# Kernel optimization log

Measured on AMD Instinct MI355X. Metric: run time of the kernel, lower is better.

Reference implementation:

```python
"""One hybrid decoder layer (Hymba-style parallel head groups, DeepNorm post-LN).

Inputs: x (BATCH, SEQ, D_MODEL) float32 plus per-layer parameters stacked on a leading DEPTH axis.
Output: (BATCH, SEQ, D_MODEL).

Per layer:
  proj = x @ w_in + b_in   (single combined projection; columns partitioned among head groups)
  group A: LongNet-style dilated causal attention, mixture over (window, dilation) in
           {(128,1),(512,4),(2048,16)}; each pattern uses keys at distances 0, d, 2d, ..., window,
           gathered by stride; per-head outputs combined with weights = softmax denominators
  group B: causal sliding-window (128) grouped-query attention with learned per-head sinks
  both groups: rotary positions (theta 10000, full head dim) on q/k; per-group RMSNorm;
  concatenation over groups -> w_out
  x <- LayerNorm(alpha * x + mixer(x));  x <- LayerNorm(alpha * x + SwiGLU(x))
"""
import math
import jax, jax.numpy as jnp
from jax import lax
import numpy as np

D_MODEL = 2048
BATCH = 1
SEQ = 16384
DEPTH = 1

MIX_WIDTH = D_MODEL
A_HEAD_DIM = 128
A_WIDTH = MIX_WIDTH // 2
A_HEADS = A_WIDTH // A_HEAD_DIM
A_PATTERNS = ((128, 1), (512, 4), (2048, 16))
B_HEAD_DIM = 64
B_WIDTH = MIX_WIDTH - A_WIDTH
B_HEADS = B_WIDTH // B_HEAD_DIM
B_KV_HEADS = 2
B_GROUP = B_HEADS // B_KV_HEADS
B_KV_WIDTH = B_KV_HEADS * B_HEAD_DIM
B_WINDOW = 128
IN_WIDTH = 3 * A_WIDTH + B_WIDTH + 2 * B_KV_WIDTH
FF_MULTIPLE = 256
D_FF = ((8 * D_MODEL + 3 * FF_MULTIPLE - 1) // (3 * FF_MULTIPLE)) * FF_MULTIPLE
BLOCK = 128
ROPE_THETA = 10000.0
ALPHA = (2 * DEPTH) ** 0.25
BETA = (8 * DEPTH) ** -0.25
LN_EPS = 1e-5
RMS_EPS = 1e-6


def layer_norm(x, g, b):
    xf = x.astype(jnp.float32)
    mu = xf.mean(-1, keepdims=True)
    var = jnp.square(xf - mu).mean(-1, keepdims=True)
    return ((xf - mu) * lax.rsqrt(var + LN_EPS) * g + b).astype(x.dtype)


def rms_norm(x, g):
    xf = x.astype(jnp.float32)
    return xf * lax.rsqrt(jnp.square(xf).mean(-1, keepdims=True) + RMS_EPS) * g


def rope(x, pos):
    half = x.shape[-1] // 2
    inv_freq = ROPE_THETA ** (-jnp.arange(half, dtype=jnp.float32) / half)
    ang = pos.astype(jnp.float32)[:, None] * inv_freq[None, :]
    cos = jnp.cos(ang)[None, :, None, :]
    sin = jnp.sin(ang)[None, :, None, :]
    x1 = x[..., :half].astype(jnp.float32)
    x2 = x[..., half:].astype(jnp.float32)
    return jnp.concatenate([x1 * cos - x2 * sin, x2 * cos + x1 * sin], axis=-1).astype(x.dtype)


def banded_attention(q, k, v, max_dist):
    """Causal banded attention in blocks of BLOCK queries.
    q (N, L, KV, G, D); k, v (N, L, KV, D); L a multiple of BLOCK; max_dist <= BLOCK.
    Query at m attends keys at m - max_dist .. m. Returns (o, mx, l):
    o (N, L, KV, G, D) normalised by its own denominator, row max mx and denominator l (N, L, KV, G), f32."""
    N, L, KV, G, D = q.shape
    nb = L // BLOCK
    qb = (q * (1.0 / math.sqrt(D))).reshape(N, nb, BLOCK, KV, G, D)

    def with_prev(t):
        t = t.reshape(N, nb, BLOCK, KV, D)
        prev = jnp.pad(t, ((0, 0), (1, 0), (0, 0), (0, 0), (0, 0)))[:, :-1]
        return jnp.concatenate([prev, t], axis=2)

    kk = with_prev(k)
    vv = with_prev(v)
    s = jnp.einsum('nbqkgd,nbskd->nbkgqs', qb, kk, preferred_element_type=jnp.float32)
    qi = jnp.arange(BLOCK)[:, None]
    kj = jnp.arange(2 * BLOCK)[None, :]
    dist = qi + BLOCK - kj
    band = (dist >= 0) & (dist <= max_dist)
    key_pos = jnp.arange(nb)[:, None] * BLOCK + jnp.arange(2 * BLOCK)[None, :] - BLOCK
    valid = band[None, :, :] & (key_pos >= 0)[:, None, :]
    s = jnp.where(valid[None, :, None, None], s, -jnp.inf)
    mx = s.max(-1)
    p = jnp.exp(s - mx[..., None])
    l = p.sum(-1)
    o = jnp.einsum('nbkgqs,nbskd->nbqkgd', p, vv.astype(jnp.float32))
    mx = jnp.moveaxis(mx, -1, 2)
    l = jnp.moveaxis(l, -1, 2)
    o = o / l[..., None]
    return (o.reshape(N, L, KV, G, D), mx.reshape(N, L, KV, G), l.reshape(N, L, KV, G))


def dilated_mixture_attention(q, k, v):
    """LongNet mixture of dilations, causal. q, k, v (B, S, H, D) -> (B, S, H, D) f32.
    Pattern (w, d): keys at distances 0, d, ..., w from the query, gathered by stride d
    (position t = m*d + r lives in residue class r at index m), then a band of w/d+1 keys."""
    B, S, H, D = q.shape
    outs, maxes, dens = [], [], []
    for window, dil in A_PATTERNS:
        L = S // dil
        Lp = -(-L // BLOCK) * BLOCK

        def stride_gather(t):
            t = jnp.swapaxes(t.reshape(B, L, dil, H, D), 1, 2).reshape(B * dil, L, H, D)
            return jnp.pad(t, ((0, 0), (0, Lp - L), (0, 0), (0, 0)))

        def unstride(t):
            t = t[:, :L, :, 0]
            t = t.reshape((B, dil, L) + t.shape[2:])
            return jnp.swapaxes(t, 1, 2).reshape((B, S) + t.shape[3:])

        o, mx, l = banded_attention(stride_gather(q)[:, :, :, None], stride_gather(k),
                                    stride_gather(v), window // dil)
        outs.append(unstride(o))
        maxes.append(unstride(mx))
        dens.append(unstride(l))
    o = jnp.stack(outs)
    mx = jnp.stack(maxes)
    l = jnp.stack(dens)
    w = l * jnp.exp(mx - mx.max(0))
    return (w[..., None] * o).sum(0) / w.sum(0)[..., None]


def sink_window_attention(q, k, v, sinks):
    """Sliding-window GQA with per-head sinks. q (B,S,KV,G,D), k,v (B,S,KV,D), sinks (KV*G,)."""
    o, mx, l = banded_attention(q, k, v, B_WINDOW - 1)
    sink = sinks.astype(jnp.float32).reshape(B_KV_HEADS, B_GROUP)
    m_all = jnp.maximum(mx, sink)
    num = l * jnp.exp(mx - m_all)
    return o * (num / (num + jnp.exp(sink - m_all)))[..., None]


def token_mixer(x, w_in, b_in, sinks, g_mix_a, g_mix_b, w_out):
    B, S, _ = x.shape
    pos = jnp.arange(S)
    proj = jnp.einsum('bsd,de->bse', x, w_in) + b_in
    cuts = [A_WIDTH, 2 * A_WIDTH, 3 * A_WIDTH, 3 * A_WIDTH + B_WIDTH, 3 * A_WIDTH + B_WIDTH + B_KV_WIDTH]
    qa, ka, va, qb, kb, vb = jnp.split(proj, cuts, axis=-1)
    qa = rope(qa.reshape(B, S, A_HEADS, A_HEAD_DIM), pos)
    ka = rope(ka.reshape(B, S, A_HEADS, A_HEAD_DIM), pos)
    va = va.reshape(B, S, A_HEADS, A_HEAD_DIM)
    ya = dilated_mixture_attention(qa, ka, va).reshape(B, S, A_WIDTH)
    qb = rope(qb.reshape(B, S, B_HEADS, B_HEAD_DIM), pos).reshape(B, S, B_KV_HEADS, B_GROUP, B_HEAD_DIM)
    kb = rope(kb.reshape(B, S, B_KV_HEADS, B_HEAD_DIM), pos)
    vb = vb.reshape(B, S, B_KV_HEADS, B_HEAD_DIM)
    yb = sink_window_attention(qb, kb, vb, sinks).reshape(B, S, B_WIDTH)
    y = jnp.concatenate([rms_norm(ya, g_mix_a), rms_norm(yb, g_mix_b)], axis=-1).astype(x.dtype)
    return jnp.einsum('bse,ed->bsd', y, w_out)


def swiglu(x, w_up, w_down):
    gate, up = jnp.split(jnp.einsum('bsd,df->bsf', x, w_up), 2, axis=-1)
    return jnp.einsum('bsf,fd->bsd', jax.nn.silu(gate) * up, w_down)


def setup_inputs(seed: int = 0) -> dict:
    key = jax.random.key(seed)
    ks = jax.random.split(key, 14)
    f32 = jnp.float32
    x = jax.random.normal(ks[0], (BATCH, SEQ, D_MODEL), f32)
    col_scale = jnp.asarray(np.concatenate([
        np.ones(2 * A_WIDTH, np.float32), np.full(A_WIDTH, BETA, np.float32),
        np.ones(B_WIDTH + B_KV_WIDTH, np.float32), np.full(B_KV_WIDTH, BETA, np.float32)]))
    w_in = jax.random.normal(ks[1], (DEPTH, D_MODEL, IN_WIDTH), f32) * (D_MODEL ** -0.5) * col_scale
    b_in = 0.02 * jax.random.normal(ks[2], (DEPTH, IN_WIDTH), f32)
    sinks = 0.5 * jax.random.normal(ks[3], (DEPTH, B_HEADS), f32)
    g_mix_a = 1.0 + 0.02 * jax.random.normal(ks[4], (DEPTH, A_WIDTH), f32)
    g_mix_b = 1.0 + 0.02 * jax.random.normal(ks[5], (DEPTH, B_WIDTH), f32)
    w_out = jax.random.normal(ks[6], (DEPTH, MIX_WIDTH, D_MODEL), f32) * (MIX_WIDTH ** -0.5) * BETA
    ln1_g = 1.0 + 0.02 * jax.random.normal(ks[7], (DEPTH, D_MODEL), f32)
    ln1_b = 0.02 * jax.random.normal(ks[8], (DEPTH, D_MODEL), f32)
    w_up = jax.random.normal(ks[9], (DEPTH, D_MODEL, 2 * D_FF), f32) * (D_MODEL ** -0.5) * BETA
    w_down = jax.random.normal(ks[10], (DEPTH, D_FF, D_MODEL), f32) * (D_FF ** -0.5) * BETA
    ln2_g = 1.0 + 0.02 * jax.random.normal(ks[11], (DEPTH, D_MODEL), f32)
    ln2_b = 0.02 * jax.random.normal(ks[12], (DEPTH, D_MODEL), f32)
    return {"x": x, "w_in": w_in, "b_in": b_in, "sinks": sinks, "g_mix_a": g_mix_a,
            "g_mix_b": g_mix_b, "w_out": w_out, "ln1_g": ln1_g, "ln1_b": ln1_b,
            "w_up": w_up, "w_down": w_down, "ln2_g": ln2_g, "ln2_b": ln2_b}


def reference(x, w_in, b_in, sinks, g_mix_a, g_mix_b, w_out, ln1_g, ln1_b, w_up, w_down, ln2_g, ln2_b):
    for i in range(DEPTH):
        mix = token_mixer(x, w_in[i], b_in[i], sinks[i], g_mix_a[i], g_mix_b[i], w_out[i])
        x = layer_norm(ALPHA * x + mix, ln1_g[i], ln1_b[i])
        x = layer_norm(ALPHA * x + swiglu(x, w_up[i], w_down[i]), ln2_g[i], ln2_b[i])
    return x
```

## Files before the change

kernel.hip:

```cpp
#include <hip/hip_runtime.h>
#include <hip/hip_cooperative_groups.h>
#include <cstdio>
#include <cstdint>
#include <cmath>
namespace pg8 {
#define PG8_LAS __attribute__((address_space(3)))
typedef unsigned short bf16_t;
typedef short bf16x8 __attribute__((ext_vector_type(8)));
typedef float f32x4 __attribute__((ext_vector_type(4)));
typedef unsigned u32x4 __attribute__((ext_vector_type(4)));
constexpr int BM = 256, BK = 64, HALF = 128, HTB = HALF * BK * 2  , STAGE_BYTES = 8 * HTB, NXCD = 8, WGM = 8;

__host__ __device__ __forceinline__ int lds_byte(int r, int c) { const int st = (r >> 4) * 2 + (c >> 5), rr = r & 15, cc = c & 31, ob = rr * 64 + cc * 2; return st * 1024 + (ob ^ (((ob >> 9) & 1) << 5)); }
__host__ __device__ __forceinline__ void stage_rc(int b, int& R, int& C) { const int st = b / 1024, sb = b % 1024, swz = sb ^ (((sb >> 9) & 1) << 5); R = (st >> 1) * 16 + swz / 64; C = (st & 1) * 32 + (swz % 64) / 2; }
__host__ __device__ __forceinline__ int perm32(int rho) { const int n = rho >> 4, i = rho & 15; return 8 * (i >> 2) + 4 * n + (i & 3); }

struct Unit { int pm, pn; };
struct Gemm { const bf16_t* A; const bf16_t* Bt; int M, N, K; };

struct StaticOrder {
    int nM, nN, nwg, G, c;
    __host__ __device__ void init(int M, int N, int G_, int c_) { nM = M / BM; nN = N / BM; nwg = nM * nN; G = G_; c = c_; }
    __host__ __device__ bool next(int i, Unit& u) const {
        const long L = (long)i * G + c; if (L >= nwg) return false;
        int wgid = (int)L; { const int q = nwg / NXCD, r = nwg % NXCD, xcd = wgid % NXCD, off = wgid / NXCD; wgid = (xcd < r ? xcd * (q + 1) : r * (q + 1) + (xcd - r) * q) + off; }
        const int nig = WGM * nN, gid = wgid / nig, fm = gid * WGM, gsz = (nM - fm) < WGM ? (nM - fm) : WGM;
        u.pm = fm + ((wgid % nig) % gsz); u.pn = (wgid % nig) / gsz; return true;
    }
    __device__ __forceinline__ void a_ready(const Unit&) const {}
    __device__ __forceinline__ void done(const Unit&) const {}
};

__device__ __forceinline__ unsigned cvt_pk_bf16(float lo, float hi) { unsigned r; asm volatile("v_cvt_pk_bf16_f32 %0, %1, %2" : "=v"(r) : "v"(lo), "v"(hi)); return r; }
struct EpiBf16 {
    static constexpr bool PERM = true, AFTER_DRAIN = false;
    bf16_t* O; int ldc; const float* bias;
    __device__ __forceinline__ void operator()(const f32x4 (&acc)[2][2][4][2], const Unit& u, int wr, int wc, int fr, int fq) const {
        const int row0 = u.pm * BM + wr * 64 + fr; const int col0 = u.pn * BM + wc * 32 + 8 * fq;
        f32x4 bv[2][2];
#pragma unroll
        for (int bj = 0; bj < 2; ++bj)
#pragma unroll
            for (int n = 0; n < 2; ++n) bv[bj][n] = *(const f32x4*)(bias + col0 + bj * HALF + 4 * n);
#pragma unroll
        for (int ai = 0; ai < 2; ++ai)
#pragma unroll
            for (int m = 0; m < 4; ++m) { bf16_t* rowp = O + (size_t)(row0 + ai * HALF + m * 16) * ldc + col0;
#pragma unroll
                for (int bj = 0; bj < 2; ++bj) { const f32x4 v0 = acc[ai][bj][m][0] + bv[bj][0], v1 = acc[ai][bj][m][1] + bv[bj][1];
                    u32x4 w; w.x = cvt_pk_bf16(v0[0], v0[1]); w.y = cvt_pk_bf16(v0[2], v0[3]); w.z = cvt_pk_bf16(v1[0], v1[1]); w.w = cvt_pk_bf16(v1[2], v1[3]);
                    *(u32x4*)(rowp + bj * HALF) = w; } }
    }
};
struct EpiRes {
    static constexpr bool PERM = false, AFTER_DRAIN = false;
    const float* base; float* out; int ldc; float alpha;
    __device__ __forceinline__ void operator()(const f32x4 (&acc)[2][2][4][2], const Unit& u, int wr, int wc, int fr, int fq) const {
        const int col0 = u.pn * BM + wc * 32 + 4 * fq;
#pragma unroll
        for (int ai = 0; ai < 2; ++ai)
#pragma unroll
            for (int m = 0; m < 4; ++m) { const size_t off = (size_t)(u.pm * BM + ai * HALF + wr * 64 + m * 16 + fr) * ldc + col0;
#pragma unroll
                for (int bj = 0; bj < 2; ++bj)
#pragma unroll
                    for (int n = 0; n < 2; ++n) { const f32x4 bs = *(const f32x4*)(base + off + bj * HALF + n * 16);
                        *(f32x4*)(out + off + bj * HALF + n * 16) = bs * alpha + acc[ai][bj][m][n]; } }
    }
};
struct EpiSwiglu {
    static constexpr bool PERM = true, AFTER_DRAIN = false;
    bf16_t* O; int ldc;
    __device__ __forceinline__ void operator()(const f32x4 (&acc)[2][2][4][2], const Unit& u, int wr, int wc, int fr, int fq) const {
        const int row0 = u.pm * BM + wr * 64 + fr; const int col0 = u.pn * HALF + wc * 32 + 8 * fq;
#pragma unroll
        for (int ai = 0; ai < 2; ++ai)
#pragma unroll
            for (int m = 0; m < 4; ++m) { bf16_t* rowp = O + (size_t)(row0 + ai * HALF + m * 16) * ldc + col0;
                float hv[8];
#pragma unroll
                for (int n = 0; n < 2; ++n)
#pragma unroll
                    for (int i = 0; i < 4; ++i) { const float gt = acc[ai][0][m][n][i], up = acc[ai][1][m][n][i];
                        const float sg = __builtin_amdgcn_rcpf(1.0f + __builtin_amdgcn_exp2f(-1.44269504089f * gt));
                        hv[n * 4 + i] = gt * sg * up; }
                u32x4 w; w.x = cvt_pk_bf16(hv[0], hv[1]); w.y = cvt_pk_bf16(hv[2], hv[3]); w.z = cvt_pk_bf16(hv[4], hv[5]); w.w = cvt_pk_bf16(hv[6], hv[7]);
                *(u32x4*)rowp = w; }
    }
};

template <class Epi, class Sched, bool ALIGN_EPI = false, bool SP2 = false>
__device__ __forceinline__ void gemm_phase(PG8_LAS unsigned char* lds, const Gemm g, const Sched& S, const Epi& E) {
    const int tid = threadIdx.x, wid = __builtin_amdgcn_readfirstlane(tid >> 6), lane = tid & 63, wr = wid >> 2, wc = wid & 3, fr = lane & 15, fq = lane >> 4;
    const int K = g.K, nt = K / BK;
    unsigned voffA[2], voffB[2];
#pragma unroll
    for (int i = 0; i < 2; ++i) { int R, C; stage_rc(tid * 16 + i * 8192, R, C); const int Rb = Epi::PERM ? ((R & ~31) + perm32(R & 31)) : R;
        voffA[i] = (unsigned)(R * K + C) * 2u; voffB[i] = (unsigned)(Rb * K + C) * 2u; }
    const size_t kstep = (size_t)(BK * 2);
    const size_t hstep = (size_t)HALF * K * 2;
    const size_t tstep = 2 * hstep;
    const unsigned ldsw = (unsigned)wid * 1024u;
    const int aoff = lds_byte(wr * 64 + fr, fq * 8), boff = lds_byte(wc * 32 + fr, fq * 8);
#define PG8_SA(b, h) (((b) * 2 + (h)) * HTB)
#define PG8_SB(b, h) ((4 + (b) * 2 + (h)) * HTB)
#define PG8_STAGE(bufoff, gbase, voff) do { _Pragma("unroll") for (int _i = 0; _i < 2; ++_i) \
        __builtin_amdgcn_global_load_lds((const unsigned*)((const char*)(gbase) + (voff)[_i]), (PG8_LAS unsigned*)(lds + (bufoff) + ldsw + _i * 8192), 16, 0, 0); } while (0)
#define PG8_LDA(dst, b, h) do { _Pragma("unroll") for (int m = 0; m < 4; ++m) _Pragma("unroll") for (int k = 0; k < 2; ++k) dst[m][k] = *(const PG8_LAS bf16x8*)(lds + PG8_SA(b, h) + aoff + m * 2048 + k * 1024); } while (0)
#define PG8_LDB(dst, b, h) do { _Pragma("unroll") for (int n = 0; n < 2; ++n) _Pragma("unroll") for (int k = 0; k < 2; ++k) dst[n][k] = *(const PG8_LAS bf16x8*)(lds + PG8_SB(b, h) + boff + n * 2048 + k * 1024); } while (0)
#define PG8_MMA(ai, bj, At, Bt) do { __builtin_amdgcn_s_setprio(1); _Pragma("unroll") for (int m = 0; m < 4; ++m) _Pragma("unroll") for (int n = 0; n < 2; ++n) _Pragma("unroll") for (int k = 0; k < 2; ++k) \
        acc[ai][bj][m][n] = __builtin_amdgcn_mfma_f32_16x16x32_bf16(Bt[n][k], At[m][k], acc[ai][bj][m][n], 0, 0, 0); __builtin_amdgcn_s_setprio(0); } while (0)
#define PG8_WAIT_V(n) asm volatile("s_waitcnt vmcnt(" #n ")" ::: "memory")
#define PG8_WAIT_L(n) asm volatile("s_waitcnt lgkmcnt(" #n ")" ::: "memory")
#define PG8_BAR __builtin_amdgcn_s_barrier()
#define PG8_SCHED __builtin_amdgcn_sched_barrier(0)
    Unit cur, nxt; int ui = 0;
    if (!S.next(0, cur)) return;
    f32x4 acc[2][2][4][2];
#pragma unroll
    for (int a = 0; a < 2; ++a)
#pragma unroll
        for (int b = 0; b < 2; ++b)
#pragma unroll
            for (int m = 0; m < 4; ++m)
#pragma unroll
                for (int n = 0; n < 2; ++n) acc[a][b][m][n] = (f32x4){0.f, 0.f, 0.f, 0.f};
    bf16x8 At[4][2], B0[2][2], B1[2][2];
    const char* cA = (const char*)g.A + (size_t)cur.pm * tstep; const char* cB = (const char*)g.Bt + (size_t)cur.pn * tstep;
    S.a_ready(cur);
    if constexpr (SP2) {
        PG8_STAGE(PG8_SB(0, 0), cB, voffB); PG8_STAGE(PG8_SB(0, 1), cB + hstep, voffB); PG8_STAGE(PG8_SA(0, 0), cA, voffA); PG8_STAGE(PG8_SA(0, 1), cA + hstep, voffA);
        if (wr == 1) PG8_BAR;
        PG8_WAIT_V(2); PG8_BAR;
        PG8_STAGE(PG8_SB(1, 0), cB + kstep, voffB); PG8_STAGE(PG8_SA(1, 0), cA + kstep, voffA); PG8_STAGE(PG8_SB(1, 1), cB + hstep + kstep, voffB);
        PG8_WAIT_V(6); PG8_BAR;
    } else {
        PG8_STAGE(PG8_SB(0, 0), cB, voffB); PG8_STAGE(PG8_SA(0, 0), cA, voffA); PG8_STAGE(PG8_SB(0, 1), cB + hstep, voffB); PG8_STAGE(PG8_SA(0, 1), cA + hstep, voffA);
        if (wr == 1) PG8_BAR;
        PG8_WAIT_V(4); PG8_BAR;
        PG8_STAGE(PG8_SB(1, 0), cB + kstep, voffB); PG8_STAGE(PG8_SA(1, 0), cA + kstep, voffA); PG8_STAGE(PG8_SB(1, 1), cB + hstep + kstep, voffB);
        PG8_WAIT_V(6); PG8_BAR;
    }
    for (;;) {
        const bool has_next = S.next(ui + 1, nxt);
        const char* nA = has_next ? (const char*)g.A + (size_t)nxt.pm * tstep : cA; const char* nB = has_next ? (const char*)g.Bt + (size_t)nxt.pn * tstep : cB;
        for (int t = 0; t < nt; t += 2) {
            const bool last = (t == nt - 2);
            const char* a1 = cA + (size_t)(t + 1) * kstep;
            const char* a2 = last ? nA : cA + (size_t)(t + 2) * kstep; const char* b2 = last ? nB : cB + (size_t)(t + 2) * kstep;
            const char* a3 = a2 + kstep; const char* b3 = b2 + kstep;
            if (last && has_next) S.a_ready(nxt);
            if constexpr (SP2) {
            PG8_LDB(B0, 0, 0); PG8_LDB(B1, 0, 1); PG8_SCHED; PG8_LDA(At, 0, 0); PG8_STAGE(PG8_SA(1, 1), a1 + hstep, voffA);
            PG8_WAIT_V(8); PG8_WAIT_L(0); PG8_BAR; PG8_MMA(0, 0, At, B0); PG8_MMA(0, 1, At, B1); PG8_BAR; PG8_SCHED;
            PG8_LDA(At, 0, 1); PG8_STAGE(PG8_SB(0, 0), b2, voffB); PG8_STAGE(PG8_SB(0, 1), b2 + hstep, voffB); PG8_STAGE(PG8_SA(0, 0), a2, voffA);
            PG8_WAIT_V(8); PG8_WAIT_L(0); PG8_BAR; PG8_MMA(1, 0, At, B0); PG8_MMA(1, 1, At, B1); PG8_BAR; PG8_SCHED;
            PG8_LDB(B0, 1, 0); PG8_LDB(B1, 1, 1); PG8_SCHED; PG8_LDA(At, 1, 0); PG8_STAGE(PG8_SA(0, 1), a2 + hstep, voffA);
            PG8_WAIT_V(8); PG8_WAIT_L(0); PG8_BAR; PG8_MMA(0, 0, At, B0); PG8_MMA(0, 1, At, B1); PG8_BAR; PG8_SCHED;
            PG8_LDA(At, 1, 1); PG8_STAGE(PG8_SB(1, 0), b3, voffB); PG8_STAGE(PG8_SB(1, 1), b3 + hstep, voffB); PG8_STAGE(PG8_SA(1, 0), a3, voffA);
            PG8_WAIT_V(8); PG8_WAIT_L(0); PG8_BAR; PG8_MMA(1, 0, At, B0); PG8_MMA(1, 1, At, B1); PG8_BAR; PG8_SCHED;
            } else {
            PG8_LDB(B0, 0, 0); PG8_SCHED; PG8_LDA(At, 0, 0); PG8_STAGE(PG8_SA(1, 1), a1 + hstep, voffA);
            PG8_WAIT_L(8); PG8_BAR; PG8_WAIT_L(0); PG8_MMA(0, 0, At, B0); PG8_BAR; PG8_SCHED;
            PG8_LDB(B1, 0, 1); PG8_STAGE(PG8_SB(0, 0), b2, voffB);
            PG8_BAR; PG8_WAIT_L(0); PG8_MMA(0, 1, At, B1); PG8_BAR;
            PG8_LDA(At, 0, 1); PG8_STAGE(PG8_SA(0, 0), a2, voffA);
            PG8_BAR; PG8_WAIT_L(0); PG8_MMA(1, 0, At, B0); PG8_BAR; PG8_SCHED;
            PG8_STAGE(PG8_SB(0, 1), b2 + hstep, voffB);
            PG8_WAIT_V(6); PG8_BAR; PG8_MMA(1, 1, At, B1); PG8_BAR;
            PG8_LDB(B0, 1, 0); PG8_SCHED; PG8_LDA(At, 1, 0); PG8_STAGE(PG8_SA(0, 1), a2 + hstep, voffA);
            PG8_WAIT_L(8); PG8_BAR; PG8_WAIT_L(0); PG8_MMA(0, 0, At, B0); PG8_BAR; PG8_SCHED;
            PG8_LDB(B1, 1, 1); PG8_STAGE(PG8_SB(1, 0), b3, voffB);
            PG8_BAR; PG8_WAIT_L(0); PG8_MMA(0, 1, At, B1); PG8_BAR;
            PG8_LDA(At, 1, 1); PG8_STAGE(PG8_SA(1, 0), a3, voffA);
            PG8_BAR; PG8_WAIT_L(0); PG8_MMA(1, 0, At, B0); PG8_BAR; PG8_SCHED;
            PG8_STAGE(PG8_SB(1, 1), b3 + hstep, voffB);
            PG8_WAIT_V(6); PG8_BAR; PG8_MMA(1, 1, At, B1); PG8_BAR;
            }
        }
        if constexpr (ALIGN_EPI) { if (wr == 0) PG8_BAR; }
        if constexpr (!Epi::AFTER_DRAIN) { E(acc, cur, wr, wc, fr, fq); S.done(cur); }
        if (!has_next) break;
#pragma unroll
        for (int a = 0; a < 2; ++a)
#pragma unroll
            for (int b = 0; b < 2; ++b)
#pragma unroll
                for (int m = 0; m < 4; ++m)
#pragma unroll
                    for (int n = 0; n < 2; ++n) acc[a][b][m][n] = (f32x4){0.f, 0.f, 0.f, 0.f};
        cur = nxt; cA = nA; cB = nB; ++ui;
        if constexpr (ALIGN_EPI) { if (wr == 1) PG8_BAR; }
    }
    PG8_WAIT_V(0);
    if constexpr (!ALIGN_EPI) { if (wr == 0) PG8_BAR; }
    PG8_BAR;
    if constexpr (Epi::AFTER_DRAIN) { E.fused(acc, cur, wr, wc, fr, fq, lds, wid, lane); S.done(cur); }
#undef PG8_SA
#undef PG8_SB
#undef PG8_STAGE
#undef PG8_LDA
#undef PG8_LDB
#undef PG8_MMA
#undef PG8_WAIT_V
#undef PG8_WAIT_L
#undef PG8_BAR
#undef PG8_SCHED
}
}

namespace cg = cooperative_groups;
#define GAS __attribute__((address_space(1)))
#define LAS __attribute__((address_space(3)))
typedef unsigned short bf16;
typedef unsigned v4u __attribute__((ext_vector_type(4)));
typedef unsigned v2u __attribute__((ext_vector_type(2)));
typedef float f32x4 __attribute__((ext_vector_type(4)));
typedef short bf16x8 __attribute__((ext_vector_type(8)));
typedef short s16x4 __attribute__((ext_vector_type(4)));

constexpr int NWAVES = 8, NTHREADS = NWAVES * 64;
constexpr int S = 16384, DM = 2048, INW = 4352, DFF = 5632, NUP = 2 * DFF;
constexpr int QA_OFF = 0, KA_OFF = 1024, VA_OFF = 2048, QB_OFF = 3072, KB_OFF = 4096, VB_OFF = 4224;
constexpr float ALPHA = 1.189207115002721f;
constexpr float LN_EPS = 1e-5f, RMS_EPS = 1e-6f;
constexpr int LDS_BYTES = 131072;

constexpr size_t MiB = 1u << 20;
constexpr size_t WS_SSQ = 0;
constexpr size_t WS_COSA = 1 * MiB, WS_SINA = 5 * MiB, WS_COSB = 9 * MiB, WS_SINB = 11 * MiB;
constexpr size_t WS_WI = 16 * MiB, WS_WO = 33 * MiB, WS_WU = 41 * MiB, WS_WD = 85 * MiB;
constexpr size_t WS_XB = 108 * MiB;
constexpr size_t WS_PROJ = 172 * MiB;
constexpr size_t WS_Y = 308 * MiB;
constexpr size_t WS_H = 172 * MiB;
constexpr size_t WS_END = 372 * MiB;
static_assert(WS_WI + (size_t)INW * DM * 2 <= WS_WO && WS_WO + (size_t)DM * DM * 2 <= WS_WU && WS_WU + (size_t)NUP * DM * 2 <= WS_WD && WS_WD + (size_t)DM * DFF * 2 <= WS_XB, "ws map (weights)");
static_assert(WS_XB + (size_t)S * DM * 2 <= WS_PROJ && WS_PROJ + (size_t)S * INW * 2 <= WS_Y && WS_Y + (size_t)S * DM * 2 <= WS_END && WS_H + (size_t)S * DFF * 2 <= WS_END, "ws map (activations)");

__device__ __forceinline__ unsigned f2bf(float f) { unsigned u = __builtin_bit_cast(unsigned, f); return (u + 0x7fffu + ((u >> 16) & 1u)) >> 16; }
__device__ __forceinline__ unsigned pk2(float lo, float hi) { return f2bf(lo) | (f2bf(hi) << 16); }
__device__ __forceinline__ float bflo(unsigned w) { return __builtin_bit_cast(float, w << 16); }
__device__ __forceinline__ float bfhi(unsigned w) { return __builtin_bit_cast(float, w & 0xffff0000u); }
#define LDS_WAIT() asm volatile("s_waitcnt lgkmcnt(0)" ::: "memory")

__device__ __forceinline__ float wave_sum(float v) {
#pragma unroll
    for (int o = 1; o < 64; o <<= 1) v += __shfl_xor(v, o);
    return v;
}

__device__ __forceinline__ void p0_transpose_item(const float* W, int K, int N, bf16* WT, int k0, int n0, int drow0, LAS float* scr, int lane) {
#pragma unroll 8
    for (int i = 0; i < 32; ++i) { const int kk = 2 * i + (lane >> 5); scr[kk * 33 + (lane & 31)] = W[(size_t)(k0 + kk) * N + n0 + (lane & 31)]; }
    LDS_WAIT(); asm volatile("" ::: "memory");
    const int c = lane & 7;
#pragma unroll
    for (int j = 0; j < 4; ++j) { const int n = (lane >> 3) + 8 * j; const LAS float* s = scr + (8 * c) * 33 + n;
        v4u o; o.x = pk2(s[0 * 33], s[1 * 33]); o.y = pk2(s[2 * 33], s[3 * 33]); o.z = pk2(s[4 * 33], s[5 * 33]); o.w = pk2(s[6 * 33], s[7 * 33]);
        *(v4u*)(WT + (size_t)(drow0 + n) * K + k0 + 8 * c) = o; }
    LDS_WAIT(); asm volatile("" ::: "memory");
}

struct Args { const float* in[13]; float* out; unsigned char* ws; };

__device__ __forceinline__ void phase_prologue(const Args& a, LAS unsigned char* lds, int gw, int NGW, int lane, int wave) {
    unsigned char* ws = a.ws;
    LAS float* scr = (LAS float*)(lds + wave * 16384);
    const float* w_in = a.in[1]; const float* w_out = a.in[6]; const float* w_up = a.in[9]; const float* w_down = a.in[10];
    bf16* Wi = (bf16*)(ws + WS_WI); bf16* Wo = (bf16*)(ws + WS_WO); bf16* Wu = (bf16*)(ws + WS_WU); bf16* Wd = (bf16*)(ws + WS_WD);
    constexpr int I_IN = (DM / 64) * (INW / 32), I_OUT = (DM / 64) * (DM / 32), I_UP = (DM / 64) * (NUP / 32), I_DN = (DFF / 64) * (DM / 32);
    constexpr int NITEMS = I_IN + I_OUT + I_UP + I_DN;
    for (int it = gw; it < NITEMS; it += NGW) {
        int r = it;
        if (r < I_IN) { const int nb = INW / 32, kb = r / nb, n0 = (r % nb) * 32; p0_transpose_item(w_in, DM, INW, Wi, kb * 64, n0, n0, scr, lane); continue; } r -= I_IN;
        if (r < I_OUT) { const int nb = DM / 32, kb = r / nb, n0 = (r % nb) * 32; p0_transpose_item(w_out, DM, DM, Wo, kb * 64, n0, n0, scr, lane); continue; } r -= I_OUT;
        if (r < I_UP) { const int nb = NUP / 32, kb = r / nb, n0 = (r % nb) * 32; const int half = n0 / DFF, rem = n0 % DFF;
            p0_transpose_item(w_up, DM, NUP, Wu, kb * 64, n0, 256 * (rem / 128) + 128 * half + (rem % 128), scr, lane); continue; } r -= I_UP;
        { const int nb = DM / 32, kb = r / nb, n0 = (r % nb) * 32; p0_transpose_item(w_down, DFF, DM, Wd, kb * 64, n0, n0, scr, lane); }
    }
    const int gt = gw * 64 + lane, NGT = NGW * 64;
    { const f32x4* x4 = (const f32x4*)a.in[0]; v4u* xb = (v4u*)(ws + WS_XB);
      for (int i = gt; i < S * DM / 8; i += NGT) { const f32x4 p = x4[2 * i], q = x4[2 * i + 1]; v4u o; o.x = pk2(p[0], p[1]); o.y = pk2(p[2], p[3]); o.z = pk2(q[0], q[1]); o.w = pk2(q[2], q[3]); xb[i] = o; } }
    { float* cA = (float*)(ws + WS_COSA); float* sA = (float*)(ws + WS_SINA); float* cB = (float*)(ws + WS_COSB); float* sB = (float*)(ws + WS_SINB);
      for (int i = gt; i < S * 96; i += NGT) { const int pos = i / 96, j = i % 96; const bool isA = j < 64; const int jj = isA ? j : j - 64;
          const double e = -(double)jj * (isA ? (13.287712379549449 / 64.0) : (13.287712379549449 / 32.0));
          const double inv = exp2(e); double turns = (double)pos * inv * 0.15915494309189535; turns -= floor(turns);
          const float fr = (float)turns; const float cv = __builtin_amdgcn_cosf(fr), sv = __builtin_amdgcn_sinf(fr);
          if (isA) { cA[pos * 64 + jj] = cv; sA[pos * 64 + jj] = sv; } else { cB[pos * 32 + jj] = cv; sB[pos * 32 + jj] = sv; } } }
    { float* ssq = (float*)(ws + WS_SSQ); for (int i = gt; i < S * 2; i += NGT) ssq[i] = 0.f; }
}

__device__ __forceinline__ void phase_rope(const Args& a, int gt, int NGT) {
    unsigned char* ws = a.ws; bf16* proj = (bf16*)(ws + WS_PROJ);
    const float* cA = (const float*)(ws + WS_COSA); const float* sA = (const float*)(ws + WS_SINA); const float* cB = (const float*)(ws + WS_COSB); const float* sB = (const float*)(ws + WS_SINB);
    for (int it = gt; it < S * 200; it += NGT) {
        const int pos = it / 200, i = it % 200; int col, pcol; const float *ct, *st;
        if (i < 128) { col = (i >> 3) * 128 + (i & 7) * 8; pcol = col + 64; ct = cA + pos * 64 + (i & 7) * 8; st = sA + pos * 64 + (i & 7) * 8; }
        else { const int j = i - 128; col = QB_OFF + (j >> 2) * 64 + (j & 3) * 8; pcol = col + 32; ct = cB + pos * 32 + (j & 3) * 8; st = sB + pos * 32 + (j & 3) * 8; }
        v4u* p1 = (v4u*)(proj + (size_t)pos * INW + col); v4u* p2 = (v4u*)(proj + (size_t)pos * INW + pcol);
        const v4u u1 = *p1, u2 = *p2; const f32x4 c0 = *(const f32x4*)ct, c1 = *(const f32x4*)(ct + 4), s0 = *(const f32x4*)st, s1 = *(const f32x4*)(st + 4);
        v4u o1, o2;
#pragma unroll
        for (int e = 0; e < 4; ++e) { const float xa = bflo(u1[e]), xb = bfhi(u1[e]), ya = bflo(u2[e]), yb = bfhi(u2[e]);
            const float ca = e < 2 ? c0[2 * e] : c1[2 * e - 4], cb = e < 2 ? c0[2 * e + 1] : c1[2 * e - 3], sa = e < 2 ? s0[2 * e] : s1[2 * e - 4], sb = e < 2 ? s0[2 * e + 1] : s1[2 * e - 3];
            o1[e] = pk2(xa * ca - ya * sa, xb * cb - yb * sb); o2[e] = pk2(ya * ca + xa * sa, yb * cb + xb * sb); }
        *p1 = o1; *p2 = o2;
    }
}

namespace att {
constexpr int VROW = 288, VBUF = 32 * VROW;
__device__ __forceinline__ s16x4 vtr(const LAS unsigned char* p) { typedef short v4i16_t __attribute__((ext_vector_type(4)));
    return __builtin_bit_cast(s16x4, __builtin_amdgcn_ds_read_tr16_b64_v4i16((LAS v4i16_t*)p)); }
__device__ __forceinline__ unsigned cvtpk(float lo, float hi) { unsigned r; asm volatile("v_cvt_pk_bf16_f32 %0, %1, %2" : "=v"(r) : "v"(lo), "v"(hi)); return r; }

template <int D> struct KF { bf16x8 k[2][D / 32]; };
template <int D> struct VF { bf16x8 v[D / 16]; };

template <int D>
__device__ __forceinline__ void load_k(KF<D>& t, const bf16* kcol, int kbase, int dil, int b, int lane) {
    const int c = lane & 15;
#pragma unroll
    for (int tt = 0; tt < 2; ++tt) { int kp = kbase + dil * (32 * b + 16 * tt + c); kp = kp < 0 ? 0 : (kp > S - 1 ? S - 1 : kp); const bf16* rp = kcol + (size_t)kp * INW;
#pragma unroll
        for (int ks = 0; ks < D / 32; ++ks) t.k[tt][ks] = *(const bf16x8*)(rp + 32 * ks); }
}
template <int D>
__device__ __forceinline__ void load_v(VF<D>& t, const bf16* vcol, int kbase, int dil, int b, int lane) {
    constexpr int CPR = D / 8;
#pragma unroll
    for (int i = 0; i < D / 16; ++i) { const int n = lane + 64 * i, row = n / CPR, ch = n % CPR; int kp = kbase + dil * (32 * b + row); kp = kp < 0 ? 0 : (kp > S - 1 ? S - 1 : kp);
        t.v[i] = *(const bf16x8*)(vcol + (size_t)kp * INW + 8 * ch); }
}

template <int D>
__device__ __forceinline__ void span(f32x4 (&o)[D / 16], float& m, float& l, const bf16x8 (&qf)[D / 32], const bf16* kcol, const bf16* vcol,
                                     int kbase, int dil, int nblk, int tqrel, int maxdist, float sc, LAS unsigned char* vl, int lane) {
    const int g = lane >> 4, q4 = (lane & 15) >> 2, p4 = lane & 3;
    constexpr int CPR = D / 8;
    KF<D> cur, nxt; VF<D> vv;
    load_k<D>(cur, kcol, kbase, dil, 0, lane); load_v<D>(vv, vcol, kbase, dil, 0, lane);
    for (int b = 0; b < nblk; ++b) {
#pragma unroll
        for (int i = 0; i < D / 16; ++i) { const int n = lane + 64 * i, row = n / CPR, ch = n % CPR; *(LAS bf16x8*)(vl + row * VROW + ch * 16) = vv.v[i]; }
        if (b + 1 < nblk) { load_k<D>(nxt, kcol, kbase, dil, b + 1, lane); load_v<D>(vv, vcol, kbase, dil, b + 1, lane); }
        f32x4 a0 = {0.f, 0.f, 0.f, 0.f}, a1 = {0.f, 0.f, 0.f, 0.f};
#pragma unroll
        for (int ks = 0; ks < D / 32; ++ks) { a0 = __builtin_amdgcn_mfma_f32_16x16x32_bf16(cur.k[0][ks], qf[ks], a0, 0, 0, 0); a1 = __builtin_amdgcn_mfma_f32_16x16x32_bf16(cur.k[1][ks], qf[ks], a1, 0, 0, 0); }
        float s[8];
#pragma unroll
        for (int e = 0; e < 8; ++e) { const int jj = 32 * b + 16 * (e >> 2) + 4 * g + (e & 3); const int dist = tqrel - dil * jj; const bool ok = ((unsigned)dist <= (unsigned)maxdist) && (kbase + dil * jj >= 0);
            const float v = (e < 4 ? a0[e & 3] : a1[e & 3]) * sc; s[e] = ok ? v : -INFINITY; }
        float ml = fmaxf(fmaxf(fmaxf(s[0], s[1]), fmaxf(s[2], s[3])), fmaxf(fmaxf(s[4], s[5]), fmaxf(s[6], s[7])));
        ml = fmaxf(ml, __shfl_xor(ml, 16)); ml = fmaxf(ml, __shfl_xor(ml, 32));
        const float mn = fmaxf(m, ml); const float ms = (mn == -INFINITY) ? 0.f : mn;
        const float alpha = __builtin_amdgcn_exp2f(m - ms);
        float p[8], ps = 0.f;
#pragma unroll
        for (int e = 0; e < 8; ++e) { p[e] = __builtin_amdgcn_exp2f(s[e] - ms); ps += p[e]; }
        l = l * alpha + ps; m = mn;
#pragma unroll
        for (int nt = 0; nt < D / 16; ++nt) o[nt] = o[nt] * alpha;
        v4u pw; pw.x = cvtpk(p[0], p[1]); pw.y = cvtpk(p[2], p[3]); pw.z = cvtpk(p[4], p[5]); pw.w = cvtpk(p[6], p[7]);
        const bf16x8 pf = __builtin_bit_cast(bf16x8, pw);
#pragma unroll
        for (int nt = 0; nt < D / 16; ++nt) {
            const s16x4 r1 = vtr(vl + (4 * g + q4) * VROW + (16 * nt + 4 * p4) * 2), r2 = vtr(vl + (16 + 4 * g + q4) * VROW + (16 * nt + 4 * p4) * 2);
            bf16x8 vf; vf[0] = r1[0]; vf[1] = r1[1]; vf[2] = r1[2]; vf[3] = r1[3]; vf[4] = r2[0]; vf[5] = r2[1]; vf[6] = r2[2]; vf[7] = r2[3];
            o[nt] = __builtin_amdgcn_mfma_f32_16x16x32_bf16(vf, pf, o[nt], 0, 0, 0);
        }
        if (b + 1 < nblk) cur = nxt;
    }
}

template <int D>
__device__ __forceinline__ void finish(const f32x4 (&o)[D / 16], float ltot, bf16* yrow  , float* ssqp, int lane) {
    const float inv = 1.0f / ltot; float sq = 0.f;
#pragma unroll
    for (int nt = 0; nt < D / 16; ++nt) { const f32x4 v = o[nt] * inv; sq += (v[0] * v[0] + v[1] * v[1]) + (v[2] * v[2] + v[3] * v[3]);
        v2u w; w.x = cvtpk(v[0], v[1]); w.y = cvtpk(v[2], v[3]); *(v2u*)(yrow + 16 * nt) = w; }
    sq += __shfl_xor(sq, 16); sq += __shfl_xor(sq, 32);
    if ((lane >> 4) == 0) atomicAdd(ssqp, sq);
}
}

__device__ __forceinline__ void phase_attention(const Args& a, LAS unsigned char* lds, int gw, int NGW, int lane, int wave) {
    unsigned char* ws = a.ws; const bf16* proj = (const bf16*)(ws + WS_PROJ); bf16* Y = (bf16*)(ws + WS_Y); float* ssq = (float*)(ws + WS_SSQ);
    const float* sinks = a.in[3];
    LAS unsigned char* vl = lds + wave * att::VBUF;
    const int c = lane & 15, g = lane >> 4;
    for (int t = gw; t < 8 * 64 * 16; t += NGW) {
        const int r = t & 15, mb = (t >> 4) & 63, h = t >> 10; const int t0 = r + 256 * mb, tq = t0 + 16 * c;
        bf16x8 qf[4];
#pragma unroll
        for (int ks = 0; ks < 4; ++ks) qf[ks] = *(const bf16x8*)(proj + (size_t)tq * INW + QA_OFF + h * 128 + 32 * ks + 8 * g);
        f32x4 o[8];
#pragma unroll
        for (int nt = 0; nt < 8; ++nt) o[nt] = (f32x4){0.f, 0.f, 0.f, 0.f};
        float m = -INFINITY, l = 0.f;
        const bf16* kcol = proj + KA_OFF + h * 128 + 8 * g; const bf16* vcol = proj + VA_OFF + h * 128;
        const float sc = 1.44269504089f * 0.08838834764831845f;
        att::span<128>(o, m, l, qf, kcol, vcol, t0 - 128, 1, 12, 16 * c + 128, 128, sc, vl, lane);
        att::span<128>(o, m, l, qf, kcol, vcol, t0 - 512, 4, 6, 16 * c + 512, 512, sc, vl, lane);
        att::span<128>(o, m, l, qf, kcol, vcol, t0 - 2048, 16, 5, 16 * c + 2048, 2048, sc, vl, lane);
        float lt = l; lt += __shfl_xor(lt, 16); lt += __shfl_xor(lt, 32);
        att::finish<128>(o, lt, Y + (size_t)tq * DM + h * 128 + 4 * g, ssq + 2 * tq, lane);
    }
    for (int t = gw; t < 16 * 1024; t += NGW) {
        const int hl = t & 7, pb = (t >> 3) & 1023, kvh = t >> 13, hq = kvh * 8 + hl; const int tq = 16 * pb + c;
        bf16x8 qf[2];
#pragma unroll
        for (int ks = 0; ks < 2; ++ks) qf[ks] = *(const bf16x8*)(proj + (size_t)tq * INW + QB_OFF + hq * 64 + 32 * ks + 8 * g);
        f32x4 o[4];
#pragma unroll
        for (int nt = 0; nt < 4; ++nt) o[nt] = (f32x4){0.f, 0.f, 0.f, 0.f};
        float m = -INFINITY, l = 0.f;
        const bf16* kcol = proj + KB_OFF + kvh * 64 + 8 * g; const bf16* vcol = proj + VB_OFF + kvh * 64;
        att::span<64>(o, m, l, qf, kcol, vcol, 16 * pb - 128, 1, 5, c + 128, 127, 1.44269504089f * 0.125f, vl, lane);
        float lt = l; lt += __shfl_xor(lt, 16); lt += __shfl_xor(lt, 32);
        lt += __builtin_amdgcn_exp2f(sinks[hq] * 1.44269504089f - m);
        att::finish<64>(o, lt, Y + (size_t)tq * DM + 1024 + hq * 64 + 4 * g, ssq + 2 * tq + 1, lane);
    }
}

__device__ __forceinline__ void phase_rms(const Args& a, int gt, int NGT) {
    unsigned char* ws = a.ws; v4u* Y = (v4u*)(ws + WS_Y); const float* ssq = (const float*)(ws + WS_SSQ);
    const float* ga = a.in[4]; const float* gb = a.in[5];
    for (int i = gt; i < S * DM / 8; i += NGT) { const int pos = i >> 8, c8 = (i & 255) * 8; const int grp = c8 >> 10;
        const float rs = 1.0f / sqrtf(ssq[2 * pos + grp] * (1.0f / 1024.0f) + RMS_EPS);
        const float* gp = grp ? gb + (c8 - 1024) : ga + c8; const f32x4 g0 = *(const f32x4*)gp, g1 = *(const f32x4*)(gp + 4);
        const v4u u = Y[i]; v4u o;
        o.x = pk2(bflo(u.x) * rs * g0[0], bfhi(u.x) * rs * g0[1]); o.y = pk2(bflo(u.y) * rs * g0[2], bfhi(u.y) * rs * g0[3]);
        o.z = pk2(bflo(u.z) * rs * g1[0], bfhi(u.z) * rs * g1[1]); o.w = pk2(bflo(u.w) * rs * g1[2], bfhi(u.w) * rs * g1[3]);
        Y[i] = o; }
}

__device__ __forceinline__ void phase_ln(float* buf, const float* gam, const float* bet, bf16* xb, int gw, int NGW, int lane) {
    for (int row = gw; row < S; row += NGW) {
        f32x4* xr = (f32x4*)(buf + (size_t)row * DM) + lane;
        f32x4 v[8]; float s = 0.f;
#pragma unroll
        for (int j = 0; j < 8; ++j) { v[j] = xr[64 * j]; s += (v[j][0] + v[j][1]) + (v[j][2] + v[j][3]); }
        const float mean = wave_sum(s) * (1.f / DM); float s2 = 0.f;
#pragma unroll
        for (int j = 0; j < 8; ++j) { v[j] = v[j] - mean; s2 += (v[j][0] * v[j][0] + v[j][1] * v[j][1]) + (v[j][2] * v[j][2] + v[j][3] * v[j][3]); }
        const float rstd = 1.f / sqrtf(wave_sum(s2) * (1.f / DM) + LN_EPS);
#pragma unroll
        for (int j = 0; j < 8; ++j) { const f32x4 gg = *((const f32x4*)gam + lane + 64 * j), bb = *((const f32x4*)bet + lane + 64 * j);
            const f32x4 ov = v[j] * rstd * gg + bb; xr[64 * j] = ov;
            if (xb) { v2u w; w.x = pk2(ov[0], ov[1]); w.y = pk2(ov[2], ov[3]); *((v2u*)(xb + (size_t)row * DM) + lane + 64 * j) = w; } }
    }
}

__global__ void __launch_bounds__(NTHREADS, 2) hymba_fwd(Args args) {
    extern __shared__ __attribute__((aligned(16))) unsigned char lds_raw[];
    LAS unsigned char* lds = (LAS unsigned char*)lds_raw;
    cg::grid_group grid = cg::this_grid();
    const int tid = threadIdx.x, lane = tid & 63, wave = __builtin_amdgcn_readfirstlane(tid >> 6);
    const int G = gridDim.x, gw = blockIdx.x * NWAVES + wave, NGW = G * NWAVES, gt = blockIdx.x * NTHREADS + tid, NGT = G * NTHREADS;
    unsigned char* ws = args.ws;
    bf16* Wi = (bf16*)(ws + WS_WI); bf16* Wo = (bf16*)(ws + WS_WO); bf16* Wu = (bf16*)(ws + WS_WU); bf16* Wd = (bf16*)(ws + WS_WD);
    bf16* XB = (bf16*)(ws + WS_XB); bf16* PROJ = (bf16*)(ws + WS_PROJ); bf16* Y = (bf16*)(ws + WS_Y); bf16* H = (bf16*)(ws + WS_H);

    phase_prologue(args, lds, gw, NGW, lane, wave);
    grid.sync();
    {
        pg8::Gemm g{XB, Wi, S, INW, DM}; pg8::StaticOrder So; So.init(S, INW, G, (int)blockIdx.x);
        pg8::EpiBf16 E{PROJ, INW, args.in[2]};
        pg8::gemm_phase<pg8::EpiBf16, pg8::StaticOrder, true, true>(lds, g, So, E);
    }
    grid.sync();
    phase_rope(args, gt, NGT);
    grid.sync();
    phase_attention(args, lds, gw, NGW, lane, wave);
    grid.sync();
    phase_rms(args, gt, NGT);
    grid.sync();
    {
        pg8::Gemm g{Y, Wo, S, DM, DM}; pg8::StaticOrder So; So.init(S, DM, G, (int)blockIdx.x);
        pg8::EpiRes E{args.in[0], args.out, DM, ALPHA};
        pg8::gemm_phase<pg8::EpiRes, pg8::StaticOrder, true, true>(lds, g, So, E);
    }
    grid.sync();
    phase_ln(args.out, args.in[7], args.in[8], XB, gw, NGW, lane);
    grid.sync();
    {
        pg8::Gemm g{XB, Wu, S, NUP, DM}; pg8::StaticOrder So; So.init(S, NUP, G, (int)blockIdx.x);
        pg8::EpiSwiglu E{H, DFF};
        pg8::gemm_phase<pg8::EpiSwiglu, pg8::StaticOrder, true, true>(lds, g, So, E);
    }
    grid.sync();
    {
        pg8::Gemm g{H, Wd, S, DM, DFF}; pg8::StaticOrder So; So.init(S, DM, G, (int)blockIdx.x);
        pg8::EpiRes E{args.out, args.out, DM, ALPHA};
        pg8::gemm_phase<pg8::EpiRes, pg8::StaticOrder, true, true>(lds, g, So, E);
    }
    grid.sync();
    phase_ln(args.out, args.in[11], args.in[12], nullptr, gw, NGW, lane);
}

extern "C" void kernel_launch(void* const* d_in, const int* in_sizes, int n_in, void* d_out, int out_size, void* d_ws, size_t ws_size, hipStream_t stream) {
    static int grid = 0;
    if (grid == 0) {
        if (n_in != 13 || in_sizes[0] != S * DM || out_size != S * DM || ws_size < WS_END) { fprintf(stderr, "kernel_launch: unexpected shapes (n_in %d, in0 %d, out %d, ws %zu)\n", n_in, n_in > 0 ? in_sizes[0] : -1, out_size, ws_size); grid = -1; return; }
        int dev = 0, cus = 0, per_cu = 0;
        if (hipGetDevice(&dev) != hipSuccess || hipDeviceGetAttribute(&cus, hipDeviceAttributeMultiprocessorCount, dev) != hipSuccess) { grid = -1; return; }
        if (hipFuncSetAttribute((const void*)hymba_fwd, hipFuncAttributeMaxDynamicSharedMemorySize, LDS_BYTES) != hipSuccess) { fprintf(stderr, "kernel_launch: hipFuncSetAttribute failed\n"); grid = -1; return; }
        if (hipOccupancyMaxActiveBlocksPerMultiprocessor(&per_cu, (const void*)hymba_fwd, NTHREADS, LDS_BYTES) != hipSuccess || per_cu < 1) { fprintf(stderr, "kernel_launch: occupancy query gave %d\n", per_cu); per_cu = 1; }
        (void)hipGetLastError();
        grid = cus * per_cu;
    }
    if (grid < 0) return;
    Args a{};
    for (int i = 0; i < 13; ++i) a.in[i] = (const float*)d_in[i];
    a.out = (float*)d_out; a.ws = (unsigned char*)d_ws;
    void* kargs[] = {&a};
    hipError_t e = hipLaunchCooperativeKernel((const void*)hymba_fwd, dim3(grid), dim3(NTHREADS), kargs, LDS_BYTES, stream);
    if (e != hipSuccess) fprintf(stderr, "cooperative launch failed: %s (grid %d)\n", hipGetErrorString(e), grid);
}
```

Measured before the change: 2.141 ms.

## Stage K tiles through LDS and pin attention heads to XCDs

K tiles are now loaded cooperatively with coalesced row-chunk loads alongside V, staged in a padded per-wave LDS buffer, and read back as MFMA fragments. The old path held current and next K in registers. Group-A attention tasks are also remapped so each XCD (blockIdx mod 8) processes a single head, aiming for better L2 reuse of that head's K/V columns. This raises LDS use per workgroup and adds LDS round trips for K in exchange for fewer registers and better locality.

After: 2.038 ms. 1.05x faster.

```diff
diff --git a/kernel.hip b/kernel.hip
--- a/kernel.hip
+++ b/kernel.hip
@@ -224,7 +224,7 @@
 constexpr int QA_OFF = 0, KA_OFF = 1024, VA_OFF = 2048, QB_OFF = 3072, KB_OFF = 4096, VB_OFF = 4224;
 constexpr float ALPHA = 1.189207115002721f;
 constexpr float LN_EPS = 1e-5f, RMS_EPS = 1e-6f;
-constexpr int LDS_BYTES = 131072;
+constexpr int LDS_BYTES = 147456;
 
 constexpr size_t MiB = 1u << 20;
 constexpr size_t WS_SSQ = 0;
@@ -310,44 +310,36 @@
 }
 
 namespace att {
-constexpr int VROW = 288, VBUF = 32 * VROW;
+constexpr int VROW = 288, KROW = 272, VBUF = 32 * VROW, KBUF = 32 * KROW, WBUF = VBUF + KBUF;
 __device__ __forceinline__ s16x4 vtr(const LAS unsigned char* p) { typedef short v4i16_t __attribute__((ext_vector_type(4)));
     return __builtin_bit_cast(s16x4, __builtin_amdgcn_ds_read_tr16_b64_v4i16((LAS v4i16_t*)p)); }
 __device__ __forceinline__ unsigned cvtpk(float lo, float hi) { unsigned r; asm volatile("v_cvt_pk_bf16_f32 %0, %1, %2" : "=v"(r) : "v"(lo), "v"(hi)); return r; }
 
-template <int D> struct KF { bf16x8 k[2][D / 32]; };
-template <int D> struct VF { bf16x8 v[D / 16]; };
+template <int D> struct KVS { bf16x8 k[D / 16]; bf16x8 v[D / 16]; };
 
 template <int D>
-__device__ __forceinline__ void load_k(KF<D>& t, const bf16* kcol, int kbase, int dil, int b, int lane) {
-    const int c = lane & 15;
-#pragma unroll
-    for (int tt = 0; tt < 2; ++tt) { int kp = kbase + dil * (32 * b + 16 * tt + c); kp = kp < 0 ? 0 : (kp > S - 1 ? S - 1 : kp); const bf16* rp = kcol + (size_t)kp * INW;
-#pragma unroll
-        for (int ks = 0; ks < D / 32; ++ks) t.k[tt][ks] = *(const bf16x8*)(rp + 32 * ks); }
-}
-template <int D>
-__device__ __forceinline__ void load_v(VF<D>& t, const bf16* vcol, int kbase, int dil, int b, int lane) {
+__device__ __forceinline__ void load_kv(KVS<D>& t, const bf16* kcol, const bf16* vcol, int kbase, int dil, int b, int lane) {
     constexpr int CPR = D / 8;
 #pragma unroll
     for (int i = 0; i < D / 16; ++i) { const int n = lane + 64 * i, row = n / CPR, ch = n % CPR; int kp = kbase + dil * (32 * b + row); kp = kp < 0 ? 0 : (kp > S - 1 ? S - 1 : kp);
-        t.v[i] = *(const bf16x8*)(vcol + (size_t)kp * INW + 8 * ch); }
+        const size_t ro = (size_t)kp * INW + 8 * ch; t.k[i] = *(const bf16x8*)(kcol + ro); t.v[i] = *(const bf16x8*)(vcol + ro); }
 }
 
 template <int D>
 __device__ __forceinline__ void span(f32x4 (&o)[D / 16], float& m, float& l, const bf16x8 (&qf)[D / 32], const bf16* kcol, const bf16* vcol,
-                                     int kbase, int dil, int nblk, int tqrel, int maxdist, float sc, LAS unsigned char* vl, int lane) {
-    const int g = lane >> 4, q4 = (lane & 15) >> 2, p4 = lane & 3;
+                                     int kbase, int dil, int nblk, int tqrel, int maxdist, float sc, LAS unsigned char* kl, LAS unsigned char* vl, int lane) {
+    const int c = lane & 15, g = lane >> 4, q4 = (lane & 15) >> 2, p4 = lane & 3;
     constexpr int CPR = D / 8;
-    KF<D> cur, nxt; VF<D> vv;
-    load_k<D>(cur, kcol, kbase, dil, 0, lane); load_v<D>(vv, vcol, kbase, dil, 0, lane);
+    KVS<D> st;
+    load_kv<D>(st, kcol, vcol, kbase, dil, 0, lane);
     for (int b = 0; b < nblk; ++b) {
 #pragma unroll
-        for (int i = 0; i < D / 16; ++i) { const int n = lane + 64 * i, row = n / CPR, ch = n % CPR; *(LAS bf16x8*)(vl + row * VROW + ch * 16) = vv.v[i]; }
-        if (b + 1 < nblk) { load_k<D>(nxt, kcol, kbase, dil, b + 1, lane); load_v<D>(vv, vcol, kbase, dil, b + 1, lane); }
+        for (int i = 0; i < D / 16; ++i) { const int n = lane + 64 * i, row = n / CPR, ch = n % CPR; *(LAS bf16x8*)(kl + row * KROW + ch * 16) = st.k[i]; *(LAS bf16x8*)(vl + row * VROW + ch * 16) = st.v[i]; }
+        if (b + 1 < nblk) load_kv<D>(st, kcol, vcol, kbase, dil, b + 1, lane);
         f32x4 a0 = {0.f, 0.f, 0.f, 0.f}, a1 = {0.f, 0.f, 0.f, 0.f};
 #pragma unroll
-        for (int ks = 0; ks < D / 32; ++ks) { a0 = __builtin_amdgcn_mfma_f32_16x16x32_bf16(cur.k[0][ks], qf[ks], a0, 0, 0, 0); a1 = __builtin_amdgcn_mfma_f32_16x16x32_bf16(cur.k[1][ks], qf[ks], a1, 0, 0, 0); }
+        for (int ks = 0; ks < D / 32; ++ks) { const bf16x8 k0 = *(const LAS bf16x8*)(kl + c * KROW + 64 * ks + 16 * g), k1 = *(const LAS bf16x8*)(kl + (16 + c) * KROW + 64 * ks + 16 * g);
+            a0 = __builtin_amdgcn_mfma_f32_16x16x32_bf16(k0, qf[ks], a0, 0, 0, 0); a1 = __builtin_amdgcn_mfma_f32_16x16x32_bf16(k1, qf[ks], a1, 0, 0, 0); }
         float s[8];
 #pragma unroll
         for (int e = 0; e < 8; ++e) { const int jj = 32 * b + 16 * (e >> 2) + 4 * g + (e & 3); const int dist = tqrel - dil * jj; const bool ok = ((unsigned)dist <= (unsigned)maxdist) && (kbase + dil * jj >= 0);
@@ -370,7 +362,6 @@
             bf16x8 vf; vf[0] = r1[0]; vf[1] = r1[1]; vf[2] = r1[2]; vf[3] = r1[3]; vf[4] = r2[0]; vf[5] = r2[1]; vf[6] = r2[2]; vf[7] = r2[3];
             o[nt] = __builtin_amdgcn_mfma_f32_16x16x32_bf16(vf, pf, o[nt], 0, 0, 0);
         }
-        if (b + 1 < nblk) cur = nxt;
     }
 }
 
@@ -388,9 +379,12 @@
 __device__ __forceinline__ void phase_attention(const Args& a, LAS unsigned char* lds, int gw, int NGW, int lane, int wave) {
     unsigned char* ws = a.ws; const bf16* proj = (const bf16*)(ws + WS_PROJ); bf16* Y = (bf16*)(ws + WS_Y); float* ssq = (float*)(ws + WS_SSQ);
     const float* sinks = a.in[3];
-    LAS unsigned char* vl = lds + wave * att::VBUF;
+    LAS unsigned char* vl = lds + wave * att::WBUF; LAS unsigned char* kl = vl + att::VBUF;
     const int c = lane & 15, g = lane >> 4;
-    for (int t = gw; t < 8 * 64 * 16; t += NGW) {
+    const int G_ = NGW / NWAVES; const bool xa = (G_ % 8) == 0; const int wpx = xa ? (G_ / 8) * NWAVES : NGW;
+    const int ti0 = xa ? ((int)(blockIdx.x >> 3) * NWAVES + wave) : gw; const int nti = xa ? 1024 : 8 * 1024;
+    for (int ti = ti0; ti < nti; ti += wpx) {
+        const int t = xa ? (((int)blockIdx.x & 7) << 10) + ti : ti;
         const int r = t & 15, mb = (t >> 4) & 63, h = t >> 10; const int t0 = r + 256 * mb, tq = t0 + 16 * c;
         bf16x8 qf[4];
 #pragma unroll
@@ -399,11 +393,11 @@
 #pragma unroll
         for (int nt = 0; nt < 8; ++nt) o[nt] = (f32x4){0.f, 0.f, 0.f, 0.f};
         float m = -INFINITY, l = 0.f;
-        const bf16* kcol = proj + KA_OFF + h * 128 + 8 * g; const bf16* vcol = proj + VA_OFF + h * 128;
+        const bf16* kcol = proj + KA_OFF + h * 128; const bf16* vcol = proj + VA_OFF + h * 128;
         const float sc = 1.44269504089f * 0.08838834764831845f;
-        att::span<128>(o, m, l, qf, kcol, vcol, t0 - 128, 1, 12, 16 * c + 128, 128, sc, vl, lane);
-        att::span<128>(o, m, l, qf, kcol, vcol, t0 - 512, 4, 6, 16 * c + 512, 512, sc, vl, lane);
-        att::span<128>(o, m, l, qf, kcol, vcol, t0 - 2048, 16, 5, 16 * c + 2048, 2048, sc, vl, lane);
+        att::span<128>(o, m, l, qf, kcol, vcol, t0 - 128, 1, 12, 16 * c + 128, 128, sc, kl, vl, lane);
+        att::span<128>(o, m, l, qf, kcol, vcol, t0 - 512, 4, 6, 16 * c + 512, 512, sc, kl, vl, lane);
+        att::span<128>(o, m, l, qf, kcol, vcol, t0 - 2048, 16, 5, 16 * c + 2048, 2048, sc, kl, vl, lane);
         float lt = l; lt += __shfl_xor(lt, 16); lt += __shfl_xor(lt, 32);
         att::finish<128>(o, lt, Y + (size_t)tq * DM + h * 128 + 4 * g, ssq + 2 * tq, lane);
     }
@@ -416,8 +410,8 @@
 #pragma unroll
         for (int nt = 0; nt < 4; ++nt) o[nt] = (f32x4){0.f, 0.f, 0.f, 0.f};
         float m = -INFINITY, l = 0.f;
-        const bf16* kcol = proj + KB_OFF + kvh * 64 + 8 * g; const bf16* vcol = proj + VB_OFF + kvh * 64;
-        att::span<64>(o, m, l, qf, kcol, vcol, 16 * pb - 128, 1, 5, c + 128, 127, 1.44269504089f * 0.125f, vl, lane);
+        const bf16* kcol = proj + KB_OFF + kvh * 64; const bf16* vcol = proj + VB_OFF + kvh * 64;
+        att::span<64>(o, m, l, qf, kcol, vcol, 16 * pb - 128, 1, 5, c + 128, 127, 1.44269504089f * 0.125f, kl, vl, lane);
         float lt = l; lt += __shfl_xor(lt, 16); lt += __shfl_xor(lt, 32);
         lt += __builtin_amdgcn_exp2f(sinks[hq] * 1.44269504089f - m);
         att::finish<64>(o, lt, Y + (size_t)tq * DM + 1024 + hq * 64 + 4 * g, ssq + 2 * tq + 1, lane);
```
